# Performance work log

Measured on AMD Instinct MI355X. Metric: run time of the kernel, lower is better.

The kernel has to match this reference:

```python
"""One layer of a hybrid decoder trunk with sandwich RMSNorm.

Token-mixing sub-layer: parallel branches with learned gates (Griffin/Hawk style merge).
  h = RMSNorm_pre(x); one combined input projection h @ w_in whose columns are split into
  [RWKV-7 r,k,v + decay / in-context-rate / gate low-rank downs | S5 input u | two per-channel gates].
  Branch A: RWKV-7 time mixing (data-dependent decay, vector-valued delta-rule state).
  Branch B: S5 diagonal complex SSM over channel groups of 16, 64 complex states per group,
            ZOH discretisation, associative scan, Re(C s) + D u, then GELU + sigmoid GLU.
  Each branch -> D_MODEL via its own projection, merged as sigmoid(gA)*A + sigmoid(gB)*B,
  then one output projection; post-RMSNorm output added to the residual.
Channel sub-layer: gated MLP with a causal depthwise conv (width 3) between up-projection and
  activation; sandwich RMSNorm.
Input x: (BATCH, SEQ, D_MODEL) float32; output: (BATCH, SEQ, D_MODEL).
"""
import math
import jax, jax.numpy as jnp
from jax import lax

D_MODEL = 1024
BATCH = 8
SEQ = 4096
DEPTH = 1

RWKV_WIDTH = D_MODEL // 2
RWKV_HEAD = 64
RWKV_HEADS = RWKV_WIDTH // RWKV_HEAD
DECAY_RANK = 64
AAA_RANK = 64
GATE_RANK = 128
RWKV_SPLITS = (RWKV_WIDTH, 2 * RWKV_WIDTH, 3 * RWKV_WIDTH,
               3 * RWKV_WIDTH + DECAY_RANK, 3 * RWKV_WIDTH + DECAY_RANK + AAA_RANK)
N_RWKV_COLS = 3 * RWKV_WIDTH + DECAY_RANK + AAA_RANK + GATE_RANK
LNX_EPS = 64e-5
S5_WIDTH = D_MODEL // 2
S5_GROUP = 16
S5_GROUPS = S5_WIDTH // S5_GROUP
S5_STATE = 64
STEP_MIN = 1e-3
STEP_MAX = 1e-1
N_IN_COLS = N_RWKV_COLS + S5_WIDTH + 2 * D_MODEL
D_FF = 256 * ((8 * D_MODEL // 3 + 255) // 256)
CONV_WIDTH = 3
NORM_EPS = 1e-6


def rms_norm(x, g):
    xf = x.astype(jnp.float32)
    y = xf * lax.rsqrt(jnp.mean(xf * xf, axis=-1, keepdims=True) + NORM_EPS)
    return y.astype(x.dtype) * g


def token_shift(p, mu):
    prev = jnp.pad(p, ((0, 0), (1, 0), (0, 0)))[:, :-1]
    return p + (prev - p) * mu


def wkv7_scan(r, decay, k, v, a_vec, b_vec):
    bsz, _, nh, n = r.shape

    def step(S, inp):
        r_t, w_t, k_t, v_t, a_t, b_t = inp
        sa = jnp.einsum('bhij,bhj->bhi', S, a_t)
        S = (S * w_t[:, :, None, :] + sa[..., None] * b_t[:, :, None, :]
             + v_t[..., None] * k_t[:, :, None, :])
        return S, jnp.einsum('bhij,bhj->bhi', S, r_t)

    xs = tuple(jnp.moveaxis(t, 1, 0) for t in (r, decay, k, v, a_vec, b_vec))
    S0 = jnp.zeros((bsz, nh, n, n), jnp.float32)
    _, ys = lax.scan(step, S0, xs)
    return jnp.moveaxis(ys, 0, 1)


def rwkv7_branch(p, mu, w0, w2, a0, a2, g2, k_k, k_a, r_k, lnx_w, lnx_b):
    dtype = p.dtype
    f32 = jnp.float32
    bsz, L, _ = p.shape
    p = token_shift(p.astype(f32), mu.astype(f32))
    r, k, v, wd, ad, gd = jnp.split(p, RWKV_SPLITS, axis=-1)
    w = -jax.nn.softplus(-(w0 + jnp.tanh(wd) @ w2)) - 0.5
    decay = jnp.exp(-jnp.exp(w))
    a = jax.nn.sigmoid(a0 + ad @ a2)
    g = jax.nn.sigmoid(gd) @ g2
    hs = (bsz, L, RWKV_HEADS, RWKV_HEAD)
    kk = (k * k_k).reshape(hs)
    kk = kk / jnp.maximum(jnp.linalg.norm(kk, axis=-1, keepdims=True), 1e-12)
    k = k * (1.0 + (a - 1.0) * k_a)
    rh, kh, vh = r.reshape(hs), k.reshape(hs), v.reshape(hs)
    ah = a.reshape(hs)
    y = wkv7_scan(rh, decay.reshape(hs), kh, vh, -kk, kk * ah)
    mean = jnp.mean(y, axis=-1, keepdims=True)
    var = jnp.mean(jnp.square(y - mean), axis=-1, keepdims=True)
    y = ((y - mean) * lax.rsqrt(var + LNX_EPS)).reshape(bsz, L, RWKV_WIDTH) * lnx_w + lnx_b
    bonus = jnp.sum(rh * kh * r_k, axis=-1, keepdims=True) * vh
    y = (y + bonus.reshape(bsz, L, RWKV_WIDTH)) * g
    return y.astype(dtype)


def s5_combine(left, right):
    a_i, b_i = left
    a_j, b_j = right
    return a_j * a_i, a_j * b_i + b_j


def s5_branch(u, a_re, a_im, b_re, b_im, c_re, c_im, d, log_step, w_glu, b_glu):
    f32 = jnp.float32
    bsz, L, _ = u.shape
    lam = lax.complex(a_re.astype(f32), a_im.astype(f32))
    dt = jnp.exp(log_step.astype(f32))[:, None]
    a_bar = jnp.exp(lam * dt)
    b_bar = ((a_bar - 1.0) / lam)[..., None] * lax.complex(b_re.astype(f32), b_im.astype(f32))
    c = lax.complex(c_re.astype(f32), c_im.astype(f32))
    ug = u.astype(f32).reshape(bsz, L, S5_GROUPS, S5_GROUP)
    bu = jnp.einsum('gpc,blgc->blgp', b_bar, ug.astype(jnp.complex64))
    a_elems = jnp.broadcast_to(a_bar, (1, L, S5_GROUPS, S5_STATE))
    _, states = lax.associative_scan(s5_combine, (a_elems, bu), axis=1)
    y = jnp.real(jnp.einsum('gcp,blgp->blgc', c, states)) + d.astype(f32).reshape(S5_GROUPS, S5_GROUP) * ug
    y = jax.nn.gelu(y.reshape(bsz, L, S5_WIDTH)).astype(u.dtype)
    return y * jax.nn.sigmoid(y @ w_glu + b_glu)


def conv_ffn(h, w_up, conv_w, conv_b, w_down):
    L = h.shape[1]
    z = h @ w_up
    zp = jnp.pad(z, ((0, 0), (CONV_WIDTH - 1, 0), (0, 0)))
    z = conv_b + sum(conv_w[j] * zp[:, j:j + L] for j in range(CONV_WIDTH))
    gate, val = jnp.split(z, 2, axis=-1)
    return (jax.nn.gelu(gate) * val) @ w_down


def setup_inputs(seed: int = 0) -> dict:
    key = jax.random.key(seed)
    ks = jax.random.split(key, 40)
    f32 = jnp.float32
    Ld, W, G, P, C, F = DEPTH, RWKV_WIDTH, S5_GROUPS, S5_STATE, S5_GROUP, D_FF

    def nrm(k, shape, scale):
        return jax.random.normal(k, shape, f32) * scale

    def gain(k, shape):
        return 1.0 + 0.05 * jax.random.normal(k, shape, f32)

    n = jnp.arange(P, dtype=f32)
    return {
        'x': nrm(ks[0], (BATCH, SEQ, D_MODEL), 1.0),
        'norm_mix_pre': gain(ks[1], (Ld, D_MODEL)),
        'norm_mix_post': gain(ks[2], (Ld, D_MODEL)),
        'norm_ffn_pre': gain(ks[3], (Ld, D_MODEL)),
        'norm_ffn_post': gain(ks[4], (Ld, D_MODEL)),
        'w_in': nrm(ks[5], (Ld, D_MODEL, N_IN_COLS), D_MODEL ** -0.5),
        'b_gate': nrm(ks[6], (Ld, 2 * D_MODEL), 0.02),
        'rwkv_shift_mu': jax.random.uniform(ks[7], (Ld, N_RWKV_COLS), f32, 0.0, 1.0),
        'rwkv_w0': jax.random.uniform(ks[8], (Ld, W), f32, -6.0, -1.0),
        'rwkv_w2': nrm(ks[9], (Ld, DECAY_RANK, W), 0.1 * DECAY_RANK ** -0.5),
        'rwkv_a0': nrm(ks[10], (Ld, W), 0.1),
        'rwkv_a2': nrm(ks[11], (Ld, AAA_RANK, W), 0.1 * AAA_RANK ** -0.5),
        'rwkv_g2': nrm(ks[12], (Ld, GATE_RANK, W), GATE_RANK ** -0.5),
        'rwkv_k_k': 0.85 + 0.05 * jax.random.normal(ks[13], (Ld, W), f32),
        'rwkv_k_a': gain(ks[14], (Ld, W)),
        'rwkv_r_k': nrm(ks[15], (Ld, RWKV_HEADS, RWKV_HEAD), 0.3),
        'rwkv_lnx_w': gain(ks[16], (Ld, W)),
        'rwkv_lnx_b': nrm(ks[17], (Ld, W), 0.02),
        's5_a_re': -0.5 + 0.01 * jax.random.normal(ks[18], (Ld, G, P), f32),
        's5_a_im': math.pi * n + 0.01 * jax.random.normal(ks[19], (Ld, G, P), f32),
        's5_b_re': nrm(ks[20], (Ld, G, P, C), (2 * C) ** -0.5),
        's5_b_im': nrm(ks[21], (Ld, G, P, C), (2 * C) ** -0.5),
        's5_c_re': nrm(ks[22], (Ld, G, C, P), P ** -0.5),
        's5_c_im': nrm(ks[23], (Ld, G, C, P), P ** -0.5),
        's5_d': nrm(ks[24], (Ld, S5_WIDTH), 1.0),
        's5_log_step': jax.random.uniform(ks[25], (Ld, G), f32, math.log(STEP_MIN), math.log(STEP_MAX)),
        's5_w_glu': nrm(ks[26], (Ld, S5_WIDTH, S5_WIDTH), S5_WIDTH ** -0.5),
        's5_b_glu': nrm(ks[27], (Ld, S5_WIDTH), 0.02),
        'w_branch_rwkv': nrm(ks[28], (Ld, W, D_MODEL), W ** -0.5),
        'w_branch_s5': nrm(ks[29], (Ld, S5_WIDTH, D_MODEL), S5_WIDTH ** -0.5),
        'w_out': nrm(ks[30], (Ld, D_MODEL, D_MODEL), D_MODEL ** -0.5),
        'ffn_w_up': nrm(ks[31], (Ld, D_MODEL, 2 * F), D_MODEL ** -0.5),
        'ffn_conv_w': nrm(ks[32], (Ld, CONV_WIDTH, 2 * F), CONV_WIDTH ** -0.5),
        'ffn_conv_b': nrm(ks[33], (Ld, 2 * F), 0.02),
        'ffn_w_down': nrm(ks[34], (Ld, F, D_MODEL), F ** -0.5),
    }


def reference(x, norm_mix_pre, norm_mix_post, norm_ffn_pre, norm_ffn_post, w_in, b_gate,
              rwkv_shift_mu, rwkv_w0, rwkv_w2, rwkv_a0, rwkv_a2, rwkv_g2, rwkv_k_k, rwkv_k_a,
              rwkv_r_k, rwkv_lnx_w, rwkv_lnx_b, s5_a_re, s5_a_im, s5_b_re, s5_b_im, s5_c_re,
              s5_c_im, s5_d, s5_log_step, s5_w_glu, s5_b_glu, w_branch_rwkv, w_branch_s5, w_out,
              ffn_w_up, ffn_conv_w, ffn_conv_b, ffn_w_down):
    for l in range(DEPTH):
        h = rms_norm(x, norm_mix_pre[l])
        proj = h @ w_in[l]
        p_rwkv = proj[..., :N_RWKV_COLS]
        u_s5 = proj[..., N_RWKV_COLS:N_RWKV_COLS + S5_WIDTH]
        gates = jax.nn.sigmoid(proj[..., N_RWKV_COLS + S5_WIDTH:] + b_gate[l])
        g_rwkv, g_s5 = jnp.split(gates, 2, axis=-1)
        o_rwkv = rwkv7_branch(p_rwkv, rwkv_shift_mu[l], rwkv_w0[l], rwkv_w2[l], rwkv_a0[l],
                              rwkv_a2[l], rwkv_g2[l], rwkv_k_k[l], rwkv_k_a[l], rwkv_r_k[l],
                              rwkv_lnx_w[l], rwkv_lnx_b[l]) @ w_branch_rwkv[l]
        o_s5 = s5_branch(u_s5, s5_a_re[l], s5_a_im[l], s5_b_re[l], s5_b_im[l], s5_c_re[l],
                         s5_c_im[l], s5_d[l], s5_log_step[l], s5_w_glu[l], s5_b_glu[l]) @ w_branch_s5[l]
        mixed = (g_rwkv * o_rwkv + g_s5 * o_s5) @ w_out[l]
        x = x + rms_norm(mixed, norm_mix_post[l])
        h = rms_norm(x, norm_ffn_pre[l])
        f = conv_ffn(h, ffn_w_up[l], ffn_conv_w[l], ffn_conv_b[l], ffn_w_down[l])
        x = x + rms_norm(f, norm_ffn_post[l])
    return x
```

## Files before the change

kernel.hip:

```cpp
#include <hip/hip_runtime.h>
#include <cstdio>
#include <cstdint>

#define LAS __attribute__((address_space(3)))
#define GAS __attribute__((address_space(1)))
typedef unsigned short bf16_t;
typedef short bf16x8 __attribute__((ext_vector_type(8)));
typedef float f32x4 __attribute__((ext_vector_type(4)));
typedef float f32x2 __attribute__((ext_vector_type(2)));
typedef unsigned u32x4 __attribute__((ext_vector_type(4)));
typedef unsigned u32x2 __attribute__((ext_vector_type(2)));
typedef GAS unsigned gu32;

constexpr int T = 32768, SEQ = 4096, NB = 8, D = 1024, NIN = 4352, NRW = 1792, RW = 512, FF = 2816, FH = 1408;
constexpr int NHEAD = 8, HD = 64, NCH = 64  , NUNIT = NB * NHEAD * NCH;
constexpr int S5G = 32, S5ROWS = T / 16, UGLD = 384;

constexpr size_t MiB = 1u << 20;
constexpr size_t WS_CTL = 0, CTL_ZERO_BYTES = 1 * MiB;
constexpr size_t WS_WIN = 1 * MiB;
constexpr size_t WS_WUP = WS_WIN + (size_t)NIN * D * 2;
constexpr size_t WS_WDN = WS_WUP + (size_t)2 * FF * D * 2;
constexpr size_t WS_WOUT = WS_WDN + (size_t)D * FF * 2;
constexpr size_t WS_WBRS = WS_WOUT + (size_t)D * D * 2;
// ... 133 lines not shown
        u.pm = fm + ((wgid % nig) % gsz); u.pn = (wgid % nig) / gsz;
        u.a = (const char*)A + (size_t)u.pm * tstepA; u.b = (const char*)Bt + (size_t)u.pn * BM * ldb * 2; return true;
    }
};

template <class Epi, class Sched, bool ALIGN_EPI = false, bool SP2 = true>
__device__ __forceinline__ void gemm_phase(LAS unsigned char* lds, const Gemm g, const Sched& S, const Epi& E, const int tid) {
    const int wid = __builtin_amdgcn_readfirstlane(tid >> 6), lane = tid & 63, wr = wid >> 2, wc = wid & 3, fr = lane & 15, fq = lane >> 4;
    const int K = g.K, nt = K / BK;
    unsigned voffA[2], voffB[2];
#pragma unroll
    for (int i = 0; i < 2; ++i) { int R, C; stage_rc(tid * 16 + i * 8192, R, C); const int Rb = Epi::PERM ? ((R & ~31) + perm32(R & 31)) : R;
        voffA[i] = g.amode ? (unsigned)((((C >> 4) * S5ROWS + (R >> 4)) * 256 + (R & 15) * 16 + (C & 15)) * 2) : (unsigned)(R * g.lda + C) * 2u; voffB[i] = (unsigned)(Rb * g.ldb + C) * 2u; }
    const size_t kstepB = (size_t)(BK * 2), kstepA = g.amode ? (size_t)4 * S5ROWS * 256 * 2 : (size_t)(BK * 2);
    const size_t hstepA = g.amode ? (size_t)8 * 256 * 2 : (size_t)HALF * g.lda * 2, hstepB = (size_t)HALF * g.ldb * 2;
    const unsigned ldsw = (unsigned)wid * 1024u;
    const int aoff = lds_byte(wr * 64 + fr, fq * 8), boff = lds_byte(wc * 32 + fr, fq * 8);
#define PG8_SA(b, h) (((b) * 2 + (h)) * HTB)
#define PG8_SB(b, h) ((4 + (b) * 2 + (h)) * HTB)
#define PG8_STAGE(bufoff, gbase, voff) do { _Pragma("unroll") for (int _i = 0; _i < 2; ++_i) \
        __builtin_amdgcn_global_load_lds((const unsigned*)((const char*)(gbase) + (voff)[_i]), (LAS unsigned*)(lds + (bufoff) + ldsw + _i * 8192), 16, 0, 0); } while (0)
#define PG8_LDA(dst, b, h) do { _Pragma("unroll") for (int m = 0; m < 4; ++m) _Pragma("unroll") for (int k = 0; k < 2; ++k) dst[m][k] = *(const LAS bf16x8*)(lds + PG8_SA(b, h) + aoff + m * 2048 + k * 1024); } while (0)
#define PG8_LDB(dst, b, h) do { _Pragma("unroll") for (int n = 0; n < 2; ++n) _Pragma("unroll") for (int k = 0; k < 2; ++k) dst[n][k] = *(const LAS bf16x8*)(lds + PG8_SB(b, h) + boff + n * 2048 + k * 1024); } while (0)
#define PG8_MMA(ai, bj, At, Bt) do { __builtin_amdgcn_s_setprio(1); _Pragma("unroll") for (int m = 0; m < 4; ++m) _Pragma("unroll") for (int n = 0; n < 2; ++n) _Pragma("unroll") for (int k = 0; k < 2; ++k) \
        acc[ai][bj][m][n] = __builtin_amdgcn_mfma_f32_16x16x32_bf16(Bt[n][k], At[m][k], acc[ai][bj][m][n], 0, 0, 0); __builtin_amdgcn_s_setprio(0); } while (0)
#define PG8_WAIT_V(n) asm volatile("s_waitcnt vmcnt(" #n ")" ::: "memory")
#define PG8_WAIT_L(n) asm volatile("s_waitcnt lgkmcnt(" #n ")" ::: "memory")
#define PG8_BAR __builtin_amdgcn_s_barrier()
#define PG8_SCHED __builtin_amdgcn_sched_barrier(0)
    Unit cur, nxt; int ui = 0;
    if (!S.next(0, cur)) return;
    f32x4 acc[2][2][4][2];
#pragma unroll
    for (int a = 0; a < 2; ++a)
#pragma unroll
        for (int b = 0; b < 2; ++b)
#pragma unroll
            for (int m = 0; m < 4; ++m)
#pragma unroll
                for (int n = 0; n < 2; ++n) acc[a][b][m][n] = (f32x4){0.f, 0.f, 0.f, 0.f};
    bf16x8 At[4][2], B0[2][2], B1[2][2];
    const char* cA = cur.a; const char* cB = cur.b;
    static_assert(SP2, "only the SP2 loop is kept");
    PG8_STAGE(PG8_SB(0, 0), cB, voffB); PG8_STAGE(PG8_SB(0, 1), cB + hstepB, voffB); PG8_STAGE(PG8_SA(0, 0), cA, voffA); PG8_STAGE(PG8_SA(0, 1), cA + hstepA, voffA);
    if (wr == 1) PG8_BAR;
    PG8_WAIT_V(2); PG8_BAR;
    PG8_STAGE(PG8_SB(1, 0), cB + kstepB, voffB); PG8_STAGE(PG8_SA(1, 0), cA + kstepA, voffA); PG8_STAGE(PG8_SB(1, 1), cB + hstepB + kstepB, voffB);
    PG8_WAIT_V(6); PG8_BAR;
    for (;;) {
        const bool has_next = S.next(ui + 1, nxt);
        const char* nA = has_next ? nxt.a : cA; const char* nB = has_next ? nxt.b : cB;
#pragma unroll 1
        for (int t = 0; t < nt; t += 2) {
            const bool last = (t == nt - 2);
            const char* a1 = cA + (size_t)(t + 1) * kstepA;
            const char* a2 = last ? nA : cA + (size_t)(t + 2) * kstepA; const char* b2 = last ? nB : cB + (size_t)(t + 2) * kstepB;
            const char* a3 = a2 + kstepA; const char* b3 = b2 + kstepB;
            PG8_LDB(B0, 0, 0); PG8_LDB(B1, 0, 1); PG8_SCHED; PG8_LDA(At, 0, 0); PG8_STAGE(PG8_SA(1, 1), a1 + hstepA, voffA);
            PG8_WAIT_V(8); PG8_WAIT_L(0); PG8_BAR; PG8_MMA(0, 0, At, B0); PG8_MMA(0, 1, At, B1); PG8_BAR; PG8_SCHED;
            PG8_LDA(At, 0, 1); PG8_STAGE(PG8_SB(0, 0), b2, voffB); PG8_STAGE(PG8_SB(0, 1), b2 + hstepB, voffB); PG8_STAGE(PG8_SA(0, 0), a2, voffA);
            PG8_WAIT_V(8); PG8_WAIT_L(0); PG8_BAR; PG8_MMA(1, 0, At, B0); PG8_MMA(1, 1, At, B1); PG8_BAR; PG8_SCHED;
            PG8_LDB(B0, 1, 0); PG8_LDB(B1, 1, 1); PG8_SCHED; PG8_LDA(At, 1, 0); PG8_STAGE(PG8_SA(0, 1), a2 + hstepA, voffA);
            PG8_WAIT_V(8); PG8_WAIT_L(0); PG8_BAR; PG8_MMA(0, 0, At, B0); PG8_MMA(0, 1, At, B1); PG8_BAR; PG8_SCHED;
            PG8_LDA(At, 1, 1); PG8_STAGE(PG8_SB(1, 0), b3, voffB); PG8_STAGE(PG8_SB(1, 1), b3 + hstepB, voffB); PG8_STAGE(PG8_SA(1, 0), a3, voffA);
            PG8_WAIT_V(8); PG8_WAIT_L(0); PG8_BAR; PG8_MMA(1, 0, At, B0); PG8_MMA(1, 1, At, B1); PG8_BAR; PG8_SCHED;
        }
        if constexpr (ALIGN_EPI) { if (wr == 0) PG8_BAR; }
        E(acc, cur, wr, wc, fr, fq);
        if (!has_next) break;
#pragma unroll
        for (int a = 0; a < 2; ++a)
#pragma unroll
            for (int b = 0; b < 2; ++b)
#pragma unroll
                for (int m = 0; m < 4; ++m)
#pragma unroll
                    for (int n = 0; n < 2; ++n) acc[a][b][m][n] = (f32x4){0.f, 0.f, 0.f, 0.f};
        cur = nxt; cA = nA; cB = nB; ++ui;
        if constexpr (ALIGN_EPI) { if (wr == 1) PG8_BAR; }
    }
    PG8_WAIT_V(0);
    if constexpr (!ALIGN_EPI) { if (wr == 0) PG8_BAR; }
    PG8_BAR;
#undef PG8_SA
#undef PG8_SB
#undef PG8_STAGE
#undef PG8_LDA
#undef PG8_LDB
#undef PG8_MMA
#undef PG8_WAIT_V
#undef PG8_WAIT_L
#undef PG8_BAR
#undef PG8_SCHED
}

template <class F> struct EpiGen8 {
    static constexpr bool PERM = true, HAS_MID = false; F f; int mid_t;
    __device__ __forceinline__ void mid(f32x4 (&)[2][2][4][2], const Unit&, int, int, int, int) const {}
    __device__ __forceinline__ void operator()(const f32x4 (&acc)[2][2][4][2], const Unit& u, int wr, int wc, int fr, int fq) const {
#pragma unroll
        for (int ai = 0; ai < 2; ++ai)
#pragma unroll
            for (int m = 0; m < 4; ++m) { const int r = ai * HALF + wr * 64 + m * 16 + fr;
#pragma unroll
                for (int bj = 0; bj < 2; ++bj) f(u, r, bj * HALF + wc * 32 + 8 * fq, acc[ai][bj][m][0], acc[ai][bj][m][1]);
                if constexpr (F::PIN) __builtin_amdgcn_sched_barrier(0); }
// ... 128 lines not shown
    {
        bf16_t* XN = (bf16_t*)(F.ws + WS_XN);
        const int nch = T / 4, split = (F.G > S5G) ? nch / 2 : 0;
#pragma unroll 1
        for (int pass = 0; pass < 2; ++pass) {
            if (pass == 0 && (s5wg || split == 0)) continue;
            const int lo = pass == 0 ? 0 : split, hi = pass == 0 ? split : nch;
            const int gw = (pass == 0 ? F.vcu - S5G : F.vcu) * NWAVES + F.wave, NGW = (pass == 0 ? F.G - S5G : F.G) * NWAVES;
#pragma unroll 1
            for (int ch = lo + gw; ch < hi; ch += NGW) {
                const int m = 4 * ch;
                f32x4 v[4][4]; float s[4];
#pragma unroll
                for (int q = 0; q < 4; ++q) { const GAS f32x4* xr = (const GAS f32x4*)(F.in[I_X] + (size_t)(m + q) * D) + F.lane;
#pragma unroll
                    for (int j = 0; j < 4; ++j) v[q][j] = __builtin_nontemporal_load((const f32x4*)(xr + 64 * j)); }
#pragma unroll
                for (int q = 0; q < 4; ++q) { s[q] = 0.f;
#pragma unroll
                    for (int j = 0; j < 4; ++j) s[q] += (v[q][j].x * v[q][j].x + v[q][j].y * v[q][j].y) + (v[q][j].z * v[q][j].z + v[q][j].w * v[q][j].w); }
#pragma unroll
                for (int q = 0; q < 4; ++q) { const float r = 1.0f / sqrtf(wave_sum(s[q]) * (1.f / D) + 1e-6f);
                    GAS u32x2* o = (GAS u32x2*)(XN + (size_t)(m + q) * D) + F.lane;
#pragma unroll
                    for (int j = 0; j < 4; ++j) { u32x2 w; w.x = cvt_pk_bf16(v[q][j].x * r, v[q][j].y * r); w.y = cvt_pk_bf16(v[q][j].z * r, v[q][j].w * r); o[64 * j] = w; } }
            }
        }
    }
}

struct EpiInProj {
    static constexpr bool PERM = true, HAS_MID = false;
    bf16_t* PR; bf16_t* UG; bf16_t* GT; const float* bg; int mid_t;
    __device__ __forceinline__ void mid(f32x4 (&)[2][2][4][2], const pg8::Unit&, int, int, int, int) const {}
    __device__ __forceinline__ void operator()(const f32x4 (&acc)[2][2][4][2], const pg8::Unit& u, int wr, int wc, int fr, int fq) const {
        f32x4 b0[2], b1[2];
        if (u.pn >= 9) {
#pragma unroll
            for (int bj = 0; bj < 2; ++bj) { const int gc = (u.pn - 9) * 256 + bj * 128 + wc * 32 + 8 * fq; b0[bj] = *(const f32x4*)(bg + gc); b1[bj] = *(const f32x4*)(bg + gc + 4); } }
#pragma unroll
        for (int ai = 0; ai < 2; ++ai)
#pragma unroll
            for (int m = 0; m < 4; ++m) { const int row = u.pm * 256 + ai * 128 + wr * 64 + m * 16 + fr;
#pragma unroll
                for (int bj = 0; bj < 2; ++bj) { const int cl = bj * 128 + wc * 32 + 8 * fq; const f32x4 v0 = acc[ai][bj][m][0], v1 = acc[ai][bj][m][1]; u32x4 w;
                    if (u.pn < 7) { w.x = cvt_pk_bf16(v0[0], v0[1]); w.y = cvt_pk_bf16(v0[2], v0[3]); w.z = cvt_pk_bf16(v1[0], v1[1]); w.w = cvt_pk_bf16(v1[2], v1[3]);
                        *(u32x4*)(PR + (size_t)row * NRW + u.pn * 256 + cl) = w; }
                    else if (u.pn < 9) { const int cr = (u.pn - 7) * 256 + cl, g = cr >> 4, c0 = cr & 15;
                        w.x = cvt_pk_bf16(v0[0], v0[1]); w.y = cvt_pk_bf16(v0[2], v0[3]); w.z = cvt_pk_bf16(v1[0], v1[1]); w.w = cvt_pk_bf16(v1[2], v1[3]);
                        *(u32x4*)(UG + ((size_t)g * S5ROWS + (row >> 4)) * UGLD + (row & 15) * 16 + c0) = w; }
                    else { const int gc = (u.pn - 9) * 256 + cl;
                        w.x = cvt_pk_bf16(fsigmoid(v0[0] + b0[bj][0]), fsigmoid(v0[1] + b0[bj][1])); w.y = cvt_pk_bf16(fsigmoid(v0[2] + b0[bj][2]), fsigmoid(v0[3] + b0[bj][3]));
                        w.z = cvt_pk_bf16(fsigmoid(v1[0] + b1[bj][0]), fsigmoid(v1[1] + b1[bj][1])); w.w = cvt_pk_bf16(fsigmoid(v1[2] + b1[bj][2]), fsigmoid(v1[3] + b1[bj][3]));
                        __builtin_nontemporal_store(w, (u32x4*)(GT + (size_t)row * 2048 + gc)); } }
                __builtin_amdgcn_sched_barrier(0); }
    }
};
struct FS5Out {
    static constexpr bool PIN = true;
    bf16_t* YSP;
    __device__ __forceinline__ void operator()(const pg8::Unit& u, int r, int cl, f32x4 v0, f32x4 v1) const {
        const int crow = u.pm * 256 + r; u32x4 w;
        w.x = cvt_pk_bf16(fgelu(v0[0]), fgelu(v0[1])); w.y = cvt_pk_bf16(fgelu(v0[2]), fgelu(v0[3])); w.z = cvt_pk_bf16(fgelu(v1[0]), fgelu(v1[1])); w.w = cvt_pk_bf16(fgelu(v1[2]), fgelu(v1[3]));
        *(u32x4*)(YSP + ((size_t)u.pn * S5ROWS + crow) * 256 + cl) = w;
    }
};
struct EpiGlu {
    static constexpr bool PERM = true, HAS_MID = false;
    const bf16_t* YSP; bf16_t* YS; const float* bglu; int mid_t;
    __device__ __forceinline__ void mid(f32x4 (&)[2][2][4][2], const pg8::Unit&, int, int, int, int) const {}
    __device__ __forceinline__ void operator()(const f32x4 (&acc)[2][2][4][2], const pg8::Unit& u, int wr, int wc, int fr, int fq) const {
        u32x4 yv[2][4][2]; f32x4 b0[2], b1[2];
#pragma unroll
        for (int bj = 0; bj < 2; ++bj) { const int col = u.pn * 256 + bj * 128 + wc * 32 + 8 * fq; b0[bj] = *(const f32x4*)(bglu + col); b1[bj] = *(const f32x4*)(bglu + col + 4); }
#pragma unroll
        for (int ai = 0; ai < 2; ++ai)
#pragma unroll
            for (int m = 0; m < 4; ++m)
#pragma unroll
                for (int bj = 0; bj < 2; ++bj) { const int row = u.pm * 256 + ai * 128 + wr * 64 + m * 16 + fr, col = u.pn * 256 + bj * 128 + wc * 32 + 8 * fq;
                    yv[ai][m][bj] = __builtin_nontemporal_load((const u32x4*)(YSP + ((size_t)(col >> 4) * S5ROWS + (row >> 4)) * 256 + (row & 15) * 16 + (col & 15))); }
#pragma unroll
        for (int ai = 0; ai < 2; ++ai)
#pragma unroll
            for (int m = 0; m < 4; ++m) {
#pragma unroll
                for (int bj = 0; bj < 2; ++bj) { const int row = u.pm * 256 + ai * 128 + wr * 64 + m * 16 + fr, col = u.pn * 256 + bj * 128 + wc * 32 + 8 * fq; float y[8]; unpack8(yv[ai][m][bj], y);
                    const f32x4 v0 = acc[ai][bj][m][0], v1 = acc[ai][bj][m][1]; u32x4 w;
                    w.x = cvt_pk_bf16(y[0] * fsigmoid(v0[0] + b0[bj][0]), y[1] * fsigmoid(v0[1] + b0[bj][1])); w.y = cvt_pk_bf16(y[2] * fsigmoid(v0[2] + b0[bj][2]), y[3] * fsigmoid(v0[3] + b0[bj][3]));
                    w.z = cvt_pk_bf16(y[4] * fsigmoid(v1[0] + b1[bj][0]), y[5] * fsigmoid(v1[1] + b1[bj][1])); w.w = cvt_pk_bf16(y[6] * fsigmoid(v1[2] + b1[bj][2]), y[7] * fsigmoid(v1[3] + b1[bj][3]));
                    *(u32x4*)(YS + (size_t)row * D + RW + col) = w; }
                __builtin_amdgcn_sched_barrier(0); }
    }
};
struct FStore {
    static constexpr bool PIN = false;
    bf16_t* O; int ldc;
    __device__ __forceinline__ void operator()(const pg8::Unit& u, int r, int cl, f32x4 v0, f32x4 v1) const {
        u32x4 w; w.x = cvt_pk_bf16(v0[0], v0[1]); w.y = cvt_pk_bf16(v0[2], v0[3]); w.z = cvt_pk_bf16(v1[0], v1[1]); w.w = cvt_pk_bf16(v1[2], v1[3]);
        *(u32x4*)(O + (size_t)(u.pm * 256 + r) * ldc + u.pn * 256 + cl) = w;
    }
};
struct EpiMergeA {
    static constexpr bool PERM = true, HAS_MID = false;
    const bf16_t* GT; bf16_t* O; int mid_t;
    __device__ __forceinline__ void mid(f32x4 (&)[2][2][4][2], const pg8::Unit&, int, int, int, int) const {}
    __device__ __forceinline__ void operator()(const f32x4 (&acc)[2][2][4][2], const pg8::Unit& u, int wr, int wc, int fr, int fq) const {
        u32x4 gv[2][4][2];
#pragma unroll
        for (int ai = 0; ai < 2; ++ai)
#pragma unroll
            for (int m = 0; m < 4; ++m)
#pragma unroll
                for (int bj = 0; bj < 2; ++bj) { const int row = u.pm * 256 + ai * 128 + wr * 64 + m * 16 + fr, col = u.pn * 256 + bj * 128 + wc * 32 + 8 * fq;
                    gv[ai][m][bj] = __builtin_nontemporal_load((const u32x4*)(GT + (size_t)row * 2048 + col)); }
#pragma unroll
        for (int ai = 0; ai < 2; ++ai)
#pragma unroll
            for (int m = 0; m < 4; ++m) {
#pragma unroll
                for (int bj = 0; bj < 2; ++bj) { const int row = u.pm * 256 + ai * 128 + wr * 64 + m * 16 + fr, col = u.pn * 256 + bj * 128 + wc * 32 + 8 * fq; float g[8]; unpack8(gv[ai][m][bj], g);
                    const f32x4 v0 = acc[ai][bj][m][0], v1 = acc[ai][bj][m][1]; u32x4 w;
                    w.x = cvt_pk_bf16(v0[0] * g[0], v0[1] * g[1]); w.y = cvt_pk_bf16(v0[2] * g[2], v0[3] * g[3]); w.z = cvt_pk_bf16(v1[0] * g[4], v1[1] * g[5]); w.w = cvt_pk_bf16(v1[2] * g[6], v1[3] * g[7]);
                    *(u32x4*)(O + (size_t)row * D + col) = w; }
                __builtin_amdgcn_sched_barrier(0); }
    }
};
struct EpiMergeB {
    static constexpr bool PERM = true, HAS_MID = false;
    const bf16_t* GT; bf16_t* O; int mid_t;
    __device__ __forceinline__ void mid(f32x4 (&)[2][2][4][2], const pg8::Unit&, int, int, int, int) const {}
    __device__ __forceinline__ void operator()(const f32x4 (&acc)[2][2][4][2], const pg8::Unit& u, int wr, int wc, int fr, int fq) const {
#pragma unroll
        for (int ai = 0; ai < 2; ++ai) {
            u32x4 gv[4][2], tv[4][2];
#pragma unroll
            for (int m = 0; m < 4; ++m)
#pragma unroll
                for (int bj = 0; bj < 2; ++bj) { const int row = u.pm * 256 + ai * 128 + wr * 64 + m * 16 + fr, col = u.pn * 256 + bj * 128 + wc * 32 + 8 * fq;
                    gv[m][bj] = __builtin_nontemporal_load((const u32x4*)(GT + (size_t)row * 2048 + 1024 + col)); tv[m][bj] = *(const u32x4*)(O + (size_t)row * D + col); }
            __builtin_amdgcn_sched_barrier(0);
#pragma unroll
            for (int m = 0; m < 4; ++m) {
#pragma unroll
                for (int bj = 0; bj < 2; ++bj) { const int row = u.pm * 256 + ai * 128 + wr * 64 + m * 16 + fr, col = u.pn * 256 + bj * 128 + wc * 32 + 8 * fq; float g[8], t1[8]; unpack8(gv[m][bj], g); unpack8(tv[m][bj], t1);
                    const f32x4 v0 = acc[ai][bj][m][0], v1 = acc[ai][bj][m][1]; u32x4 w;
                    w.x = cvt_pk_bf16(t1[0] + v0[0] * g[0], t1[1] + v0[1] * g[1]); w.y = cvt_pk_bf16(t1[2] + v0[2] * g[2], t1[3] + v0[3] * g[3]);
                    w.z = cvt_pk_bf16(t1[4] + v1[0] * g[4], t1[5] + v1[1] * g[5]); w.w = cvt_pk_bf16(t1[6] + v1[2] * g[6], t1[7] + v1[3] * g[7]);
                    *(u32x4*)(O + (size_t)row * D + col) = w; }
                __builtin_amdgcn_sched_barrier(0); }
        }
    }
};
struct UpOrder {
    const bf16_t* H2; const bf16_t* Wt; int G, c;
    __device__ bool next(int i, pg8::Unit& u) const {
        constexpr int nM = NB * 16, nN = 22, nwg = nM * nN;
        const long L = (long)i * G + c; if (L >= nwg) return false;
        int wgid = (int)L; { const int q = nwg / 8, r = nwg % 8, xcd = wgid % 8, off = wgid / 8; wgid = (xcd < r ? xcd * (q + 1) : r * (q + 1) + (xcd - r) * q) + off; }
        const int nig = 8 * nN, gid = wgid / nig, fm = gid * 8, gsz = (nM - fm) < 8 ? (nM - fm) : 8;
        u.pm = fm + ((wgid % nig) % gsz); u.pn = (wgid % nig) / gsz;
        u.a = (const char*)H2 + ((size_t)u.pm * 256 * D) * 2; u.b = (const char*)(Wt + (size_t)u.pn * 256 * D); return true;
    }
};
template <int CTRL> __device__ __forceinline__ unsigned dppu(unsigned v) { return (unsigned)__builtin_amdgcn_update_dpp(0, (int)v, CTRL, 0xf, 0xf, true); }
struct EpiConvAct {
    static constexpr bool PERM = true, HAS_MID = false;
    bf16_t* ACT; const float* cw; const float* cb; LAS unsigned* EX; unsigned long long* HZ; unsigned* tmo; int mid_t;
    __device__ __forceinline__ void mid(f32x4 (&)[2][2][4][2], const pg8::Unit&, int, int, int, int) const {}
    __device__ __forceinline__ void operator()(f32x4 (&acc)[2][2][4][2], const pg8::Unit& u, int wr, int wc, int fr, int fq) const {
        const int b = u.pm >> 4, k = u.pm & 15, t0 = 256 * k;
        u32x2 zp[2][2][4][2];
#pragma unroll
        for (int ai = 0; ai < 2; ++ai)
#pragma unroll
            for (int bj = 0; bj < 2; ++bj)
#pragma unroll
                for (int m = 0; m < 4; ++m)
#pragma unroll
                    for (int n = 0; n < 2; ++n) { const f32x4 v = acc[ai][bj][m][n]; u32x2 w; w.x = cvt_pk_bf16(v[0], v[1]); w.y = cvt_pk_bf16(v[2], v[3]); zp[ai][bj][m][n] = w; }
        if (fr >= 14) {
#pragma unroll
            for (int ai = 0; ai < 2; ++ai)
#pragma unroll
                for (int bj = 0; bj < 2; ++bj)
#pragma unroll
                    for (int n = 0; n < 2; ++n) *(LAS u32x2*)(EX + (((wc * 4 + 2 * ai + wr) * 2 + (fr - 14)) * 32 + bj * 16 + fq * 4 + n * 2)) = zp[ai][bj][3][n]; }
        if (wr == 1 && k < 15 && fr >= 14) {
            unsigned long long* hz = HZ + ((size_t)(u.pm * 22 + u.pn) * 8 + wc * 2 + (fr - 14)) * 32;
#pragma unroll
            for (int bj = 0; bj < 2; ++bj)
#pragma unroll
                for (int n = 0; n < 2; ++n) { __hip_atomic_store(hz + bj * 16 + fq * 4 + n * 2, (1ull << 32) | zp[1][bj][3][n].x, RLX_AGENT); __hip_atomic_store(hz + bj * 16 + fq * 4 + n * 2 + 1, (1ull << 32) | zp[1][bj][3][n].y, RLX_AGENT); }
        }
        asm volatile("s_waitcnt lgkmcnt(0)" ::: "memory"); __builtin_amdgcn_s_barrier(); asm volatile("" ::: "memory");
        const int ch0 = u.pn * 128 + wc * 32 + 8 * fq;
        f32x4 wg[2][3], wv[2][3], bg[2], bv[2];
#pragma unroll
        for (int n = 0; n < 2; ++n) {
#pragma unroll
            for (int j = 0; j < 3; ++j) { wg[n][j] = *(const f32x4*)(cw + (size_t)j * 2 * FF + ch0 + 4 * n); wv[n][j] = *(const f32x4*)(cw + (size_t)j * 2 * FF + FF + ch0 + 4 * n); }
            bg[n] = *(const f32x4*)(cb + ch0 + 4 * n); bv[n] = *(const f32x4*)(cb + FF + ch0 + 4 * n); }
#pragma unroll
        for (int gi = 1; gi <= 8; ++gi) {
// ... 655 lines not shown
    PH(0) if (IN(0)) { p0_prologue(F); }
    SEAM(0);
    PH(1) if (IN(1)) {
        pg8::Gemm g{D, D, D, 0}; pg8::StaticOrder S; S.init(WSB(WS_XN), WSB(WS_WIN), D, D, T, NIN, F.G, bx);
        EpiInProj E{WSB(WS_PR), WSB(WS_UG), WSB(WS_GATES), F.in[I_BGATE], 0};
        pg8::gemm_phase<EpiInProj, pg8::StaticOrder, true>(F.lds, g, S, E, F.tid);
        { const int rem = ((T / 256) * (NIN / 256)) % F.G;
          if (rem == 0) p0_late_mats(F, bx * NWAVES + F.wave, F.G * NWAVES); else if (bx >= rem) p0_late_mats(F, (bx - rem) * NWAVES + F.wave, (F.G - rem) * NWAVES); }
    }
    SEAM(1);
    PH(2) if (IN(2)) {
        PrePf pf;
        if (F.vcu < NB * NCH) { rwkv_pre_fetch(F, (((F.vcu >> 6) * NHEAD) << 6) + (F.vcu & 63), true, pf, F.tid); rwkv_pre_put_w(F.lds, pf, F.tid); }
        {
            LAS f32x4* TB = (LAS f32x4*)(F.lds + XTRA_OFF + 4096);
            if (F.tid < NRW / 4) TB[F.tid] = ((const f32x4*)F.in[I_MU])[F.tid];
            const int pq = F.tid >> 7, pi = F.tid & 127;
            const float* psrc = pq == 0 ? F.in[I_W0] : pq == 1 ? F.in[I_A0] : pq == 2 ? F.in[I_KK] : F.in[I_KA];
            TB[NRW / 4 + F.tid] = ((const f32x4*)psrc)[pi];
            if (F.tid < 128) TB[NRW / 4 + 512 + F.tid] = ((const f32x4*)F.in[I_RK])[F.tid];
            BAR_LDS();
        }
        for (int pc = F.vcu; pc < NB * NCH; pc += F.G) {
#pragma unroll 1
            for (int hh = 0; hh < NHEAD; ++hh) { const int bq = pc >> 6, cq = pc & 63, u = ((bq * NHEAD + hh) << 6) + cq;
                const int un = (hh < NHEAD - 1) ? u + 64 : ((pc + F.G < NB * NCH) ? ((((pc + F.G) >> 6) * NHEAD) << 6) + ((pc + F.G) & 63) : NUNIT);
                rwkv_pre_unit(F, u, un, hh == 0, hh == NHEAD - 1, pf); } }
        BAR_LDS();
        pg8::Gemm g{256, UGLD, 256, 0}; S5Order S{WSB(WS_UG), WSB(WS_B1A), 256, F.G, bx};
        EpiSloc E{(float*)(F.ws + WS_SLOC), 0};
        pg8::gemm_phase<EpiSloc, S5Order, true>(F.lds, g, S, E, F.tid);
    }
    SEAM(2);
    PH(3) if (IN(3)) {
        for (int gb = F.vcu; gb < S5G * NB; gb += F.G) s5_scan_block(F, gb);
        for (int it = F.vcu; it < NB * NHEAD * 4; it += F.G) rwkv_scan_block(F, it);
    }
    SEAM(3);
    PH(4) if (IN(4)) {
        rwkv_out_units(F);
        VM_WAIT(); __syncthreads();
        pg8::Gemm g{384, UGLD, 384, 0}; S5Order S{WSB(WS_UG), WSB(WS_B1B), 384, F.G, bx};
        pg8::EpiGen8<FS5Out> E{FS5Out{WSB(WS_YSP)}, 0};
        pg8::gemm_phase<pg8::EpiGen8<FS5Out>, S5Order, true>(F.lds, g, S, E, F.tid);
    }
    SEAM(4);
    PH(5) if (IN(5)) {
        pg8::Gemm g{RW, RW, RW, 1}; pg8::StaticOrder S; S.init(WSB(WS_YSP), WSB(WS_WGLU), RW, RW, T, RW, F.G, bx); S.tstepA = (size_t)16 * 256 * 2;
        EpiGlu E{WSB(WS_YSP), (bf16_t*)(F.dout + DO_YRS), F.in[I_BGLU], 0};
        pg8::gemm_phase<EpiGlu, pg8::StaticOrder, true>(F.lds, g, S, E, F.tid);
    }
    SEAM(5);
    PH(6) if (IN(6)) {
        pg8::Gemm g{RW, D, D, 0};
        { pg8::StaticOrder S; S.init((const bf16_t*)(F.dout + DO_YRS), WSB(WS_WBRS), D, D, T, D, F.G, bx);
          EpiMergeA E{WSB(WS_GATES), WSB(WS_MERGED), 0};
          pg8::gemm_phase<EpiMergeA, pg8::StaticOrder, true>(F.lds, g, S, E, F.tid); }
        { pg8::StaticOrder S; S.init((const bf16_t*)(F.dout + DO_YRS) + RW, WSB(WS_WBRS) + RW, D, D, T, D, F.G, bx);
          EpiMergeB E{WSB(WS_GATES), WSB(WS_MERGED), 0};
          pg8::gemm_phase<EpiMergeB, pg8::StaticOrder, true>(F.lds, g, S, E, F.tid); }
    }
    SEAM(6);
    PH(7) if (IN(7)) {
        pg8::Gemm g{D, D, D, 0}; pg8::StaticOrder S; S.init(WSB(WS_MERGED), WSB(WS_WOUT), D, D, T, D, F.G, bx);
        EpiRowStat E{WSB(WS_MIXED), (float*)(F.ws + WS_STAT1), 0};
        pg8::gemm_phase<EpiRowStat, pg8::StaticOrder, false>(F.lds, g, S, E, F.tid);
    }
    SEAM(7);
    PH(8) if (IN(8)) { p8_rows(F);
        for (size_t i = (size_t)bx * 512 + F.tid; i < HZ_BYTES / 16; i += (size_t)F.G * 512) ((u32x4*)(F.ws + WS_HZ))[i] = (u32x4){0u, 0u, 0u, 0u}; }
    SEAM(8);
    PH(9) if (IN(9)) {
        pg8::Gemm g{D, D, D, 0}; UpOrder S{WSB(WS_H2), WSB(WS_WUP), F.G, bx};
        EpiConvAct E{WSB(WS_ACT), F.in[I_CONVW], F.in[I_CONVB], (LAS unsigned*)(F.lds + XTRA_OFF), (unsigned long long*)(F.ws + WS_HZ), (unsigned*)(F.ctl + 2), 0};
        pg8::gemm_phase<EpiConvAct, UpOrder, true>(F.lds, g, S, E, F.tid);
    }
    SEAM(9);
    PH(10) if (IN(10)) {
        pg8::Gemm g{FF, FF, FF, 0}; pg8::StaticOrder S; S.init(WSB(WS_ACT), WSB(WS_WDN), FF, FF, T, D, F.G, bx);
        EpiRowStat E{WSB(WS_F), (float*)(F.ws + WS_STAT2), 0};
        pg8::gemm_phase<EpiRowStat, pg8::StaticOrder, false>(F.lds, g, S, E, F.tid);
    }
    SEAM(10);
    if (IN(11)) p12_rows(F);
#undef IN
#undef INQ
#undef SEAM
#undef WSB
}

extern "C" void kernel_launch(void* const* d_in, const int* in_sizes, int n_in, void* d_out, int out_size, void* d_ws, size_t ws_size, hipStream_t stream) {
    static int grid = 0;
    if (grid == 0) {
        if (n_in != 35 || in_sizes[0] != T * D || out_size != T * D || ws_size < WS_END) { fprintf(stderr, "kernel_launch: unexpected shapes: n_in %d in0 %d out %d ws %zu (need %zu)\n", n_in, n_in > 0 ? in_sizes[0] : -1, out_size, ws_size, (size_t)WS_END); grid = -1; return; }
        int dev = 0, cus = 0, per_cu = 0;
        if (hipGetDevice(&dev) != hipSuccess || hipDeviceGetAttribute(&cus, hipDeviceAttributeMultiprocessorCount, dev) != hipSuccess) { fprintf(stderr, "kernel_launch: device query failed\n"); grid = -1; return; }
        if (hipFuncSetAttribute((const void*)fwd_kernel, hipFuncAttributeMaxDynamicSharedMemorySize, LDS_BYTES) != hipSuccess) { fprintf(stderr, "kernel_launch: hipFuncSetAttribute failed\n"); grid = -1; return; }
        if (hipOccupancyMaxActiveBlocksPerMultiprocessor(&per_cu, (const void*)fwd_kernel, NWAVES * 64, LDS_BYTES) != hipSuccess || per_cu < 1) fprintf(stderr, "kernel_launch: occupancy query reports %d blocks per CU\n", per_cu);
        (void)hipGetLastError();
        grid = cus;
    }
    if (grid < 0) return;
    if (hipMemsetAsync((char*)d_ws + WS_CTL, 0, CTL_ZERO_BYTES, stream) != hipSuccess) { fprintf(stderr, "kernel_launch: memset failed\n"); return; }
    Args a{};
    for (int i = 0; i < 35; ++i) a.in[i] = (const float*)d_in[i];
    a.out = (float*)d_out; a.ws = (unsigned char*)d_ws;
#if MK_PER_PHASE
    for (int ph = 0; ph < NPHASE; ++ph) { a.ph_lo = ph; a.ph_hi = ph + 1; hipLaunchKernelGGL(fwd_kernel, dim3(grid), dim3(NWAVES * 64), LDS_BYTES, stream, a); }
#else
    a.ph_lo = 0; a.ph_hi = NPHASE;
    hipLaunchKernelGGL(fwd_kernel, dim3(grid), dim3(NWAVES * 64), LDS_BYTES, stream, a);
#endif
    const hipError_t le = hipPeekAtLastError();
// ... 3 lines not shown
```

Before: 1.457 ms.

## Fuse the two branch-projection GEMMs into one K=1024 GEMM with mid-loop gate rescale

The RWKV and S5 branch projections were two separate K=512 GEMMs, with the second epilogue re-reading the partial merged output and adding to it. They are now one K=1024 GEMM. Partway through the K loop, a mid hook rescales the accumulator by gA/gB so the final epilogue only multiplies by gB. The gate tensor is also written in a tile-permuted layout so each lane's loads are contiguous. This removes a full read-modify-write of the merged buffer and one GEMM pass, at the cost of an fp32 reciprocal rescale that can lose precision if gB is tiny.

```diff
diff --git a/kernel.hip b/kernel.hip
--- a/kernel.hip
+++ b/kernel.hip
@@ -209,6 +209,7 @@
         const char* nA = has_next ? nxt.a : cA; const char* nB = has_next ? nxt.b : cB;
 #pragma unroll 1
         for (int t = 0; t < nt; t += 2) {
+            if constexpr (Epi::HAS_MID) { if (t == E.mid_t) { E.mid(acc, cur, wr, wc, fr, fq); PG8_SCHED; } }
             const bool last = (t == nt - 2);
             const char* a1 = cA + (size_t)(t + 1) * kstepA;
             const char* a2 = last ? nA : cA + (size_t)(t + 2) * kstepA; const char* b2 = last ? nB : cB + (size_t)(t + 2) * kstepB;
@@ -443,7 +444,7 @@
                     else { const int gc = (u.pn - 9) * 256 + cl;
                         w.x = cvt_pk_bf16(fsigmoid(v0[0] + b0[bj][0]), fsigmoid(v0[1] + b0[bj][1])); w.y = cvt_pk_bf16(fsigmoid(v0[2] + b0[bj][2]), fsigmoid(v0[3] + b0[bj][3]));
                         w.z = cvt_pk_bf16(fsigmoid(v1[0] + b1[bj][0]), fsigmoid(v1[1] + b1[bj][1])); w.w = cvt_pk_bf16(fsigmoid(v1[2] + b1[bj][2]), fsigmoid(v1[3] + b1[bj][3]));
-                        __builtin_nontemporal_store(w, (u32x4*)(GT + (size_t)row * 2048 + gc)); } }
+                        __builtin_nontemporal_store(w, (u32x4*)(GT + ((size_t)(u.pm * 8 + (u.pn - 9)) << 16) + (((wr * 4 + wc) * 16 + (ai * 4 + m) * 2 + bj) << 9) + (fq * 16 + fr) * 8)); } }
                 __builtin_amdgcn_sched_barrier(0); }
     }
 };
@@ -492,19 +493,40 @@
         *(u32x4*)(O + (size_t)(u.pm * 256 + r) * ldc + u.pn * 256 + cl) = w;
     }
 };
-struct EpiMergeA {
-    static constexpr bool PERM = true, HAS_MID = false;
+struct EpiMerge {
+    static constexpr bool PERM = true, HAS_MID = true;
     const bf16_t* GT; bf16_t* O; int mid_t;
-    __device__ __forceinline__ void mid(f32x4 (&)[2][2][4][2], const pg8::Unit&, int, int, int, int) const {}
+    __device__ __forceinline__ void mid(f32x4 (&acc)[2][2][4][2], const pg8::Unit& u, int wr, int wc, int fr, int fq) const {
+        unsigned vo = (unsigned)((((wr * 4 + wc) * 16) << 9) + (fq * 16 + fr) * 8) * 2u; asm volatile("" : "+v"(vo));
+        const char* gr = (const char*)(GT + ((size_t)(u.pm * 8 + u.pn) << 16)); const char* gs = (const char*)(GT + ((size_t)(u.pm * 8 + 4 + u.pn) << 16));
+#pragma unroll
+        for (int ai = 0; ai < 2; ++ai)
+#pragma unroll
+            for (int m = 0; m < 4; ++m) {
+                u32x4 a[2], b[2];
+#pragma unroll
+                for (int bj = 0; bj < 2; ++bj) { const unsigned go = vo + (unsigned)((((ai * 4 + m) * 2 + bj) << 9) * 2); a[bj] = __builtin_nontemporal_load((const u32x4*)(gr + go)); b[bj] = __builtin_nontemporal_load((const u32x4*)(gs + go)); }
+                __builtin_amdgcn_sched_barrier(0);
+#pragma unroll
+                for (int bj = 0; bj < 2; ++bj) {
+                    const unsigned aw[4] = {a[bj].x, a[bj].y, a[bj].z, a[bj].w}, bw[4] = {b[bj].x, b[bj].y, b[bj].z, b[bj].w};
+#pragma unroll
+                    for (int h = 0; h < 4; ++h) {
+                        acc[ai][bj][m][h >> 1][2 * (h & 1)] *= bf_lo(aw[h]) * __builtin_amdgcn_rcpf(bf_lo(bw[h]));
+                        acc[ai][bj][m][h >> 1][2 * (h & 1) + 1] *= bf_hi(aw[h]) * __builtin_amdgcn_rcpf(bf_hi(bw[h])); } }
+                __builtin_amdgcn_sched_barrier(0);
+            }
+    }
     __device__ __forceinline__ void operator()(const f32x4 (&acc)[2][2][4][2], const pg8::Unit& u, int wr, int wc, int fr, int fq) const {
+        const size_t lo = ((size_t)((wr * 4 + wc) * 16) << 9) + (fq * 16 + fr) * 8;
+        const bf16_t* gs = GT + ((size_t)(u.pm * 8 + 4 + u.pn) << 16) + lo;
         u32x4 gv[2][4][2];
 #pragma unroll
         for (int ai = 0; ai < 2; ++ai)
 #pragma unroll
             for (int m = 0; m < 4; ++m)
 #pragma unroll
-                for (int bj = 0; bj < 2; ++bj) { const int row = u.pm * 256 + ai * 128 + wr * 64 + m * 16 + fr, col = u.pn * 256 + bj * 128 + wc * 32 + 8 * fq;
-                    gv[ai][m][bj] = __builtin_nontemporal_load((const u32x4*)(GT + (size_t)row * 2048 + col)); }
+                for (int bj = 0; bj < 2; ++bj) gv[ai][m][bj] = __builtin_nontemporal_load((const u32x4*)(gs + (((ai * 4 + m) * 2 + bj) << 9)));
 #pragma unroll
         for (int ai = 0; ai < 2; ++ai)
 #pragma unroll
@@ -515,32 +537,6 @@
                     w.x = cvt_pk_bf16(v0[0] * g[0], v0[1] * g[1]); w.y = cvt_pk_bf16(v0[2] * g[2], v0[3] * g[3]); w.z = cvt_pk_bf16(v1[0] * g[4], v1[1] * g[5]); w.w = cvt_pk_bf16(v1[2] * g[6], v1[3] * g[7]);
                     *(u32x4*)(O + (size_t)row * D + col) = w; }
                 __builtin_amdgcn_sched_barrier(0); }
-    }
-};
-struct EpiMergeB {
-    static constexpr bool PERM = true, HAS_MID = false;
-    const bf16_t* GT; bf16_t* O; int mid_t;
-    __device__ __forceinline__ void mid(f32x4 (&)[2][2][4][2], const pg8::Unit&, int, int, int, int) const {}
-    __device__ __forceinline__ void operator()(const f32x4 (&acc)[2][2][4][2], const pg8::Unit& u, int wr, int wc, int fr, int fq) const {
-#pragma unroll
-        for (int ai = 0; ai < 2; ++ai) {
-            u32x4 gv[4][2], tv[4][2];
-#pragma unroll
-            for (int m = 0; m < 4; ++m)
-#pragma unroll
-                for (int bj = 0; bj < 2; ++bj) { const int row = u.pm * 256 + ai * 128 + wr * 64 + m * 16 + fr, col = u.pn * 256 + bj * 128 + wc * 32 + 8 * fq;
-                    gv[m][bj] = __builtin_nontemporal_load((const u32x4*)(GT + (size_t)row * 2048 + 1024 + col)); tv[m][bj] = *(const u32x4*)(O + (size_t)row * D + col); }
-            __builtin_amdgcn_sched_barrier(0);
-#pragma unroll
-            for (int m = 0; m < 4; ++m) {
-#pragma unroll
-                for (int bj = 0; bj < 2; ++bj) { const int row = u.pm * 256 + ai * 128 + wr * 64 + m * 16 + fr, col = u.pn * 256 + bj * 128 + wc * 32 + 8 * fq; float g[8], t1[8]; unpack8(gv[m][bj], g); unpack8(tv[m][bj], t1);
-                    const f32x4 v0 = acc[ai][bj][m][0], v1 = acc[ai][bj][m][1]; u32x4 w;
-                    w.x = cvt_pk_bf16(t1[0] + v0[0] * g[0], t1[1] + v0[1] * g[1]); w.y = cvt_pk_bf16(t1[2] + v0[2] * g[2], t1[3] + v0[3] * g[3]);
-                    w.z = cvt_pk_bf16(t1[4] + v1[0] * g[4], t1[5] + v1[1] * g[5]); w.w = cvt_pk_bf16(t1[6] + v1[2] * g[6], t1[7] + v1[3] * g[7]);
-                    *(u32x4*)(O + (size_t)row * D + col) = w; }
-                __builtin_amdgcn_sched_barrier(0); }
-        }
     }
 };
 struct UpOrder {
@@ -1302,13 +1298,9 @@
     }
     SEAM(5);
     PH(6) if (IN(6)) {
-        pg8::Gemm g{RW, D, D, 0};
-        { pg8::StaticOrder S; S.init((const bf16_t*)(F.dout + DO_YRS), WSB(WS_WBRS), D, D, T, D, F.G, bx);
-          EpiMergeA E{WSB(WS_GATES), WSB(WS_MERGED), 0};
-          pg8::gemm_phase<EpiMergeA, pg8::StaticOrder, true>(F.lds, g, S, E, F.tid); }
-        { pg8::StaticOrder S; S.init((const bf16_t*)(F.dout + DO_YRS) + RW, WSB(WS_WBRS) + RW, D, D, T, D, F.G, bx);
-          EpiMergeB E{WSB(WS_GATES), WSB(WS_MERGED), 0};
-          pg8::gemm_phase<EpiMergeB, pg8::StaticOrder, true>(F.lds, g, S, E, F.tid); }
+        pg8::Gemm g{D, D, D, 0}; pg8::StaticOrder S; S.init((const bf16_t*)(F.dout + DO_YRS), WSB(WS_WBRS), D, D, T, D, F.G, bx);
+        EpiMerge E{WSB(WS_GATES), WSB(WS_MERGED), RW / 64};
+        pg8::gemm_phase<EpiMerge, pg8::StaticOrder, true>(F.lds, g, S, E, F.tid);
     }
     SEAM(6);
     PH(7) if (IN(7)) {
```

New measurement: 1.439 ms. About the same (-1.3%).
